# Kernel tuning notes

Hardware: AMD Instinct MI355X
Metric: run time of the kernel (lower is better)

The kernel has to match this reference:

```python
import math
import jax, jax.numpy as jnp
from jax import lax

D_MODEL = 1024
BATCH = 4
SEQ = 4096
DEPTH = 4
DEC_BATCH = 128
DEC_SEQ = 4
PAST_LEN = 2048
PAGE_SIZE = 128

N_MIXERS = 3
N_A = (DEPTH + 2) // 3
N_B = (DEPTH + 1) // 3
N_C = DEPTH // 3
DEEPNORM_ALPHA = (2 * DEPTH) ** 0.25
DEEPNORM_BETA = (8 * DEPTH) ** -0.25
LN_EPS = 1e-5
NORM_EPS = 1e-6
D_FF = 2816
PLE_DIM = 256
A_CHUNK = 128
A_INNER = 2 * D_MODEL
A_GROUPS = 16
A_GROUP_DIM = A_INNER // A_GROUPS
GDN_H = 8
GDN_DK = D_MODEL // GDN_H
GDN_DV = D_MODEL // GDN_H
GDN_WK = GDN_H * GDN_DK
GDN_WV = GDN_H * GDN_DV
GDN_QKV = 2 * GDN_WK + GDN_WV
GDN_PROJ = GDN_QKV + GDN_WV + 2 * GDN_H
GDN_CONV = 4
GDN_CHUNK = 64
NSA_H = 16
NSA_DH = D_MODEL // NSA_H
NSA_G = 4
NSA_HG = NSA_H // NSA_G
NSA_L_CMP = 32
NSA_L_SLC = 64
NSA_CMP_PER_SLC = NSA_L_SLC // NSA_L_CMP
NSA_N_SEL = 16
NSA_WINDOW = 512
NSA_WIN_QBLK = 128
NSA_SEL_ROWS = 128
NSA_CMP_HID = 256
NSA_Q = NSA_H * NSA_DH
NSA_KV = NSA_G * NSA_DH
NSA_PROJ = NSA_Q + 6 * NSA_KV + 3 * NSA_H
NSA_FORCE = 100.0
NEG_INF = -1e30
NUM_BUCKETS = 32
MAX_DISTANCE = 128


def layer_norm(x, g, b):
    xf = x.astype(jnp.float32)
    mu = xf.mean(-1, keepdims=True)
    var = jnp.square(xf - mu).mean(-1, keepdims=True)
    y = (xf - mu) * lax.rsqrt(var + LN_EPS) * g.astype(jnp.float32) + b.astype(jnp.float32)
    return y.astype(x.dtype)


def rms_norm(x, g):
    xf = x.astype(jnp.float32)
    return xf * lax.rsqrt(jnp.square(xf).mean(-1, keepdims=True) + NORM_EPS) * g.astype(jnp.float32)


def l2_normalize(x):
    xf = x.astype(jnp.float32)
    return (xf * lax.rsqrt(jnp.square(xf).sum(-1, keepdims=True) + NORM_EPS)).astype(x.dtype)


def post_norm(x, y, g, b):
    return layer_norm(DEEPNORM_ALPHA * x + y, g, b)


def swiglu(x, w_up, w_down):
    a, b = jnp.split(x @ w_up, 2, axis=-1)
    return (jax.nn.silu(a) * b) @ w_down


def masked_softmax(logits, mask, axis=-1):
    p = jax.nn.softmax(jnp.where(mask, logits, NEG_INF), axis=axis)
    return jnp.where(mask, p, 0.0)


def t5_bucket(dist):
    n = jnp.maximum(dist, 0)
    max_exact = NUM_BUCKETS // 2
    nf = jnp.maximum(n, 1).astype(jnp.float32)
    large = max_exact + (jnp.log(nf / max_exact) / math.log(MAX_DISTANCE / max_exact)
                         * (NUM_BUCKETS - max_exact)).astype(jnp.int32)
    large = jnp.minimum(large, NUM_BUCKETS - 1)
    return jnp.where(n < max_exact, n, large)


def t5_bias(tab, dist):
    return tab.astype(jnp.float32)[t5_bucket(dist)]


def chunk_mlp_mixer(x, w_in, ln_g, ln_b, w_s, b_s, w_out):
    B, T, _ = x.shape
    h = jax.nn.gelu(x @ w_in)
    u, v = h[..., :A_INNER], h[..., A_INNER:]
    v = layer_norm(v, ln_g, ln_b)
    n_chunks = -(-T // A_CHUNK)
    vb = jnp.pad(v, ((0, 0), (0, n_chunks * A_CHUNK - T), (0, 0)))
    vb = vb.reshape(B, n_chunks, A_CHUNK, A_GROUPS, A_GROUP_DIM)
    causal = jnp.tril(jnp.ones((A_CHUNK, A_CHUNK), bool))
    w_causal = jnp.where(causal, w_s, 0.0)
    s = jnp.einsum('gts,bnsgd->bntgd', w_causal, vb) + b_s.T[:, :, None]
    s = s.reshape(B, n_chunks * A_CHUNK, A_INNER)[:, :T]
    return (u * s) @ w_out, v


def gated_delta_chunked(q, k, v, g, beta, s0):
    B, T, H, _ = q.shape
    DV = v.shape[-1]
    C = min(GDN_CHUNK, T)
    n = -(-T // C)
    pad = n * C - T

    def blocks(a):
        a = jnp.pad(a, [(0, 0), (0, pad)] + [(0, 0)] * (a.ndim - 2))
        a = a.reshape((B, n, C) + a.shape[2:])
        return jnp.moveaxis(a, (1, 3), (0, 2)).astype(jnp.float32)

    qc, kc, vc, gc, bc = blocks(q), blocks(k), blocks(v), blocks(g), blocks(beta)
    gcum = jnp.cumsum(gc, axis=-1)
    incl = jnp.tril(jnp.ones((C, C), bool))
    strict = jnp.tril(jnp.ones((C, C), bool), -1)
    diff = gcum[..., :, None] - gcum[..., None, :]
    decay = jnp.where(incl, jnp.exp(jnp.where(incl, diff, 0.0)), 0.0)
    kbeta = kc * bc[..., None]
    a_mat = jnp.where(strict, jnp.einsum('nbhid,nbhjd->nbhij', kbeta, kc) * decay, 0.0)
    eye = jnp.eye(C, dtype=jnp.float32)
    t_inv = lax.linalg.triangular_solve(a_mat + eye, jnp.broadcast_to(eye, a_mat.shape),
                                        left_side=True, lower=True, unit_diagonal=True)
    u = t_inv @ (vc * bc[..., None])
    w = t_inv @ (kbeta * jnp.exp(gcum)[..., None])
    qk = jnp.where(incl, jnp.einsum('nbhid,nbhjd->nbhij', qc, kc) * decay, 0.0)

    def step(s, inp):
        q_i, k_i, u_i, w_i, g_i, qk_i = inp
        v_new = u_i - w_i @ s
        o_i = (q_i * jnp.exp(g_i)[..., None]) @ s + qk_i @ v_new
        g_last = g_i[..., -1:]
        s = s * jnp.exp(g_last)[..., None] + jnp.einsum(
            'bhcd,bhce->bhde', k_i * jnp.exp(g_last - g_i)[..., None], v_new)
        return s, o_i

    s_final, o = lax.scan(step, s0.astype(jnp.float32), (qc, kc, u, w, gcum, qk))
    o = jnp.moveaxis(o, (0, 2), (1, 3)).reshape(B, n * C, H, DV)[:, :T]
    return o, s_final.astype(s0.dtype)


def gated_deltanet_mixer(x, conv_buf, s0, w_in, conv_w, a_log, dt_bias, norm_g, w_out):
    B, T, _ = x.shape
    proj = x @ w_in
    qkv = proj[..., :GDN_QKV]
    z = proj[..., GDN_QKV:GDN_QKV + GDN_WV]
    b_logit = proj[..., GDN_QKV + GDN_WV:GDN_QKV + GDN_WV + GDN_H]
    a_logit = proj[..., GDN_QKV + GDN_WV + GDN_H:]
    xc = jnp.concatenate([conv_buf.astype(qkv.dtype), qkv], axis=1)
    conv = xc[:, 0:T] * conv_w[0]
    for j in range(1, GDN_CONV):
        conv = conv + xc[:, j:j + T] * conv_w[j]
    qkv = jax.nn.silu(conv)
    new_buf = xc[:, -(GDN_CONV - 1):]
    q = l2_normalize(qkv[..., :GDN_WK].reshape(B, T, GDN_H, GDN_DK)) * (GDN_DK ** -0.5)
    k = l2_normalize(qkv[..., GDN_WK:2 * GDN_WK].reshape(B, T, GDN_H, GDN_DK))
    v = qkv[..., 2 * GDN_WK:].reshape(B, T, GDN_H, GDN_DV)
    beta = jax.nn.sigmoid(b_logit)
    g = -jnp.exp(a_log) * jax.nn.softplus(a_logit + dt_bias)
    o, s_new = gated_delta_chunked(q, k, v, g, beta, s0)
    o = rms_norm(o, norm_g) * jax.nn.silu(z.reshape(B, T, GDN_H, GDN_DV)).astype(jnp.float32)
    return o.astype(x.dtype).reshape(B, T, GDN_WV) @ w_out, new_buf, s_new


def nsa_compress(rows, pe, w1, w2):
    B, Tk, G, dh = rows.shape
    n_cmp = Tk // NSA_L_CMP
    blk = rows[:, :n_cmp * NSA_L_CMP].reshape(B, n_cmp, NSA_L_CMP, G, dh) + pe[:, None, :]
    flat = jnp.swapaxes(blk, 2, 3).reshape(B, n_cmp, G, NSA_L_CMP * dh)
    return jax.nn.gelu(flat @ w1) @ w2


def nsa_compressed_attn(q, q_pos, k_cmp, v_cmp, tab):
    B, T, H, dh = q.shape
    n_cmp = k_cmp.shape[1]
    qg = q.reshape(B, T, NSA_G, NSA_HG, dh)
    s = jnp.einsum('btghd,bngd->bghtn', qg, k_cmp).astype(jnp.float32) * (dh ** -0.5)
    blk_end = jnp.arange(n_cmp) * NSA_L_CMP + NSA_L_CMP - 1
    dist = q_pos[:, None] - blk_end[None, :]
    bias = t5_bias(tab, dist).reshape(T, n_cmp, NSA_G, NSA_HG).transpose(2, 3, 0, 1)
    p = masked_softmax(s + bias, dist >= 0)
    o = jnp.einsum('bghtn,bngd->btghd', p.astype(v_cmp.dtype), v_cmp).reshape(B, T, H, dh)
    return o, p


def nsa_select_blocks(p_cmp, q_pos, n_keys):
    n_slc = -(-n_keys // NSA_L_SLC)
    ps = p_cmp.sum(axis=2)
    ps = jnp.pad(ps, ((0, 0), (0, 0), (0, 0), (0, n_slc * NSA_CMP_PER_SLC - ps.shape[-1])))
    ps = ps.reshape(ps.shape[:3] + (n_slc, NSA_CMP_PER_SLC)).sum(-1)
    j = jnp.arange(n_slc)[None, :]
    jq = (q_pos // NSA_L_SLC)[:, None]
    forced = (j == 0) | (j == jq) | (j == jq - 1)
    score = jnp.where(forced, NSA_FORCE, jnp.where(j > jq, -1.0, ps))
    _, idx = lax.top_k(score, min(NSA_N_SEL, n_slc))
    return idx


def nsa_selected_attn(q, q_pos, k_slc, v_slc, blk_idx, tab):
    B, T, H, dh = q.shape
    Tk = k_slc.shape[1]
    n_slc = -(-Tk // NSA_L_SLC)
    n_sel = blk_idx.shape[-1]

    def to_blocks(a):
        a = jnp.pad(a, ((0, 0), (0, n_slc * NSA_L_SLC - Tk), (0, 0), (0, 0)))
        return a.reshape(B, n_slc, NSA_L_SLC, NSA_G, dh).transpose(0, 3, 1, 2, 4)

    kb, vb = to_blocks(k_slc), to_blocks(v_slc)
    N = B * T
    n_steps = -(-N // NSA_SEL_ROWS)
# ... rest of the reference not shown
```

## Files before the change

kernel.hip:

```cpp
#include <hip/hip_runtime.h>
#include <cstdio>
#include <cstdint>
namespace pg8 {
#define PG8_LAS __attribute__((address_space(3)))
typedef unsigned short bf16_t;
typedef short bf16x8 __attribute__((ext_vector_type(8)));
typedef float f32x4 __attribute__((ext_vector_type(4)));
typedef unsigned u32x4 __attribute__((ext_vector_type(4)));
constexpr int BM = 256, BK = 64, HALF = 128, HTB = HALF * BK * 2  , STAGE_BYTES = 8 * HTB, NXCD = 8, WGM = 8;

__host__ __device__ __forceinline__ int lds_byte(int r, int c) { const int st = (r >> 4) * 2 + (c >> 5), rr = r & 15, cc = c & 31, ob = rr * 64 + cc * 2; return st * 1024 + (ob ^ (((ob >> 9) & 1) << 5)); }
__host__ __device__ __forceinline__ void stage_rc(int b, int& R, int& C) { const int st = b / 1024, sb = b % 1024, swz = sb ^ (((sb >> 9) & 1) << 5); R = (st >> 1) * 16 + swz / 64; C = (st & 1) * 32 + (swz % 64) / 2; }
__host__ __device__ __forceinline__ int perm32(int rho) { const int n = rho >> 4, i = rho & 15; return 8 * (i >> 2) + 4 * n + (i & 3); }

struct Unit { int pm, pn; };
struct Gemm { const bf16_t* A; const bf16_t* Bt; int M, N, K; };

struct StaticOrder {
    int nM, nN, nwg, G, c;
    __host__ __device__ void init(int M, int N, int G_, int c_) { nM = M / BM; nN = N / BM; nwg = nM * nN; G = G_; c = c_; }
    __host__ __device__ bool next(int i, Unit& u) const {
        const long L = (long)i * G + c; if (L >= nwg) return false;
        int wgid = (int)L; { const int q = nwg / NXCD, r = nwg % NXCD, xcd = wgid % NXCD, off = wgid / NXCD; wgid = (xcd < r ? xcd * (q + 1) : r * (q + 1) + (xcd - r) * q) + off; }
        const int nig = WGM * nN, gid = wgid / nig, fm = gid * WGM, gsz = (nM - fm) < WGM ? (nM - fm) : WGM;
// ... 221 lines not shown
#undef PG8_SB
#undef PG8_STAGE
#undef PG8_LDA
#undef PG8_LDB
#undef PG8_MMA
#undef PG8_WAIT_V
#undef PG8_WAIT_L
#undef PG8_BAR
#undef PG8_SCHED
}
}
constexpr int NWAVES = 8;
constexpr int MP = 16384, MS = 512, M = 16896, D = 1024, DFF = 2816, PLE = 256, SEQ = 4096, NB = 4, DB = 128, DSQ = 4;
constexpr int NBIN = 4352, NBIN_REAL = 4112, NCIN = 2816, NCIN_REAL = 2608;
constexpr int CMP_ROWS = 34816;
constexpr float ALPHA = 1.681792830507429f, LN_EPS = 1e-5f, NORM_EPS = 1e-6f;
constexpr size_t O_YP = 0, O_YS = 16777216, O_AV = 17301504, O_GSP = 19398656, O_GCP = 19922944, O_GSS = 19959808, O_GCS = 36737024,
                 O_KVP = 37916672, O_WINP = 54693888, O_KVS = 55742464, O_WINS = 56266752, O_END = 56528896;
constexpr size_t CTL_BYTES = 1u << 20;
constexpr size_t SZ_WUP = (size_t)5632 * 1024 * 2, SZ_WDN = (size_t)1024 * 2816 * 2, SZ_WG = (size_t)1024 * 1024 * 2, SZ_WP = (size_t)1024 * 256 * 2,
                 SZ_WAIN = (size_t)4096 * 1024 * 2, SZ_WAOUT = (size_t)1024 * 2048 * 2, SZ_WBIN = (size_t)NBIN * 1024 * 2, SZ_WCIN = (size_t)NCIN * 1024 * 2, SZ_WC1 = (size_t)256 * 2048 * 2;
constexpr size_t WS_WUP = CTL_BYTES, WS_WDN = WS_WUP + 8 * SZ_WUP, WS_WG = WS_WDN + 8 * SZ_WDN, WS_WP = WS_WG + 4 * SZ_WG, WS_WAIN = WS_WP + 4 * SZ_WP, WS_WAOUT = WS_WAIN + 2 * SZ_WAIN,
                 WS_WBIN = WS_WAOUT + 2 * SZ_WAOUT, WS_WBOUT = WS_WBIN + SZ_WBIN, WS_WCIN = WS_WBOUT + SZ_WG, WS_WCOUT = WS_WCIN + SZ_WCIN, WS_WC1 = WS_WCOUT + SZ_WG;
constexpr size_t WS_X = WS_WC1 + 2 * SZ_WC1;
constexpr size_t WS_XN = WS_X + (size_t)M * 1024 * 4;
constexpr size_t WS_XNB = WS_XN + (size_t)M * 1024 * 2;
constexpr size_t WS_PRE = WS_XNB + (size_t)M * 1024 * 2;
constexpr size_t WS_H = WS_PRE + (size_t)M * 1024 * 4;
constexpr size_t WS_PBF = WS_H + (size_t)M * 2816 * 2;
constexpr size_t WS_PP = WS_PBF + (size_t)4 * M * 256 * 2;
constexpr size_t WS_MIX = WS_PP + (size_t)4 * M * 1024 * 4;
constexpr size_t WA_U = WS_MIX, WA_V = WA_U + (size_t)M * 2048 * 2, WA_US = WA_V + (size_t)M * 2048 * 4, WA_ST = WA_US + (size_t)M * 2048 * 2, WA_END = WA_ST + (size_t)M * 8;
constexpr size_t GUNITS = 2048;
constexpr size_t WB_PROJ = WS_MIX, WB_W = WB_PROJ + (size_t)M * NBIN * 4, WB_U = WB_W + GUNITS * 64 * 128 * 4, WB_QG = WB_U + GUNITS * 64 * 128 * 4, WB_KD = WB_QG + GUNITS * 64 * 128 * 4,
                 WB_QK = WB_KD + GUNITS * 64 * 128 * 4, WB_EG = WB_QK + GUNITS * 64 * 64 * 4, WB_O = WB_EG + 65536, WB_OG = WB_O + (size_t)M * 1024 * 4, WB_END = WB_OG + (size_t)M * 1024 * 2;
constexpr size_t WC_PROJ = WS_MIX, WC_ACMP = WC_PROJ + (size_t)M * NCIN * 4, WC_HC = WC_ACMP + (size_t)2 * CMP_ROWS * 2048 * 2, WC_KCV = WC_HC + (size_t)2 * CMP_ROWS * 256 * 2,
                 WC_OA = WC_KCV + (size_t)2 * CMP_ROWS * 64 * 4, WC_KSB = WC_OA + (size_t)M * 1024 * 2, WC_VST = WC_KSB + (size_t)16 * SEQ * 64 * 2, WC_KWB = WC_VST + (size_t)16 * SEQ * 64 * 2, WC_VWT = WC_KWB + (size_t)16 * SEQ * 64 * 2,
                 WC_KCB = WC_VWT + (size_t)16 * SEQ * 64 * 2, WC_VCT = WC_KCB + (size_t)16 * 128 * 64 * 2, WC_END = WC_VCT + (size_t)16 * 128 * 64 * 2;
constexpr size_t WS_END = (WB_END > WC_END ? (WB_END > WA_END ? WB_END : WA_END) : (WC_END > WA_END ? WC_END : WA_END));
static_assert(WS_X % 256 == 0 && WS_MIX % 256 == 0 && WB_W % 256 == 0 && WC_ACMP % 256 == 0, "alignment");
constexpr int CW_TMO = 0, CW_BAR = 4096;
constexpr int LDS_BYTES = 147456, MISC_OFF = LDS_BYTES - 512;

#define GAS __attribute__((address_space(1)))
#define LAS __attribute__((address_space(3)))
typedef unsigned short bf16;
typedef float f32x4 __attribute__((ext_vector_type(4)));
typedef float f32x2 __attribute__((ext_vector_type(2)));
typedef unsigned u32x2 __attribute__((ext_vector_type(2)));
typedef unsigned u32x4 __attribute__((ext_vector_type(4)));
#define LDS_WAIT() asm volatile("s_waitcnt lgkmcnt(0)" ::: "memory")
__device__ __forceinline__ unsigned f2bf(float f) { unsigned u = __builtin_bit_cast(unsigned, f); return (u + 0x7fffu + ((u >> 16) & 1u)) >> 16; }
__device__ __forceinline__ unsigned pk2(float lo, float hi) { return f2bf(lo) | (f2bf(hi) << 16); }
__device__ __forceinline__ float bf2f(bf16 b) { return __builtin_bit_cast(float, ((unsigned)b) << 16); }
__device__ __forceinline__ float wave_sum(float v) {
#pragma unroll
    for (int o = 1; o < 64; o <<= 1) v += __shfl_xor(v, o);
    return v;
}
__device__ __forceinline__ float wave_max(float v) {
#pragma unroll
    for (int o = 1; o < 64; o <<= 1) v = fmaxf(v, __shfl_xor(v, o));
    return v;
}
__device__ __forceinline__ float sigmoid_f(float x) { return 1.0f / (1.0f + __expf(-x)); }
__device__ __forceinline__ float siluf(float x) { return x * sigmoid_f(x); }
__device__ __forceinline__ float readlane_f(float v, int k) { return __builtin_bit_cast(float, __builtin_amdgcn_readlane(__builtin_bit_cast(int, v), k)); }
typedef short bf16x8_t __attribute__((ext_vector_type(8)));
#define MFMA16(a, b, cc) __builtin_amdgcn_mfma_f32_16x16x32_bf16((a), (b), (cc), 0, 0, 0)
#define XB_TMO      128
#define XB_XCNT(j)  (256  + 64 * (j))
#define XB_XSUB(j)  (1280 + 64 * (j))
#define XB_XGEN(j)  (2304 + 64 * (j))
#define XB_TOP      3328
#define XB_TOPGEN   3392
#define XCD_BAR_WORDS 3456
// ... 78 lines not shown
        if (n < N) { u32x4 o; o.x = pk2(s[0 * 33], s[1 * 33]); o.y = pk2(s[2 * 33], s[3 * 33]); o.z = pk2(s[4 * 33], s[5 * 33]); o.w = pk2(s[6 * 33], s[7 * 33]);
            int drow = n; if (mode == 1) { const int half = n >= DFF ? 1 : 0, idx = n - half * DFF; drow = (idx >> 7) * 256 + half * 128 + (idx & 127); }
            *(u32x4*)(WT + (size_t)drow * K + k0 + 8 * cch) = o; } }
    LDS_WAIT(); asm volatile("" ::: "memory");
}
__device__ __forceinline__ void prologue_phase(const Ctx& c) {
    LAS float* scr = (LAS float*)(c.lds + c.wave * 16384);
    constexpr int IT_UP = 16 * 176, IT_DN = 44 * 32, IT_G = 16 * 32, IT_P = 4 * 32, IT_AIN = 16 * 128, IT_AOUT = 32 * 32, IT_BIN = 16 * 129, IT_CIN = 16 * 82, IT_C1 = 32 * 8;
    constexpr int NIT = 8 * IT_UP + 8 * IT_DN + 4 * IT_G + 4 * IT_P + 2 * IT_AIN + 2 * IT_AOUT + IT_BIN + IT_G + IT_CIN + IT_G + 2 * IT_C1;
    for (int it = c.gw; it < NIT; it += c.NGW) {
        int r = it, mi;
        if (r < 8 * IT_UP) { mi = r / IT_UP; tr_item(c.in[I_WUP] + (size_t)mi * 1024 * 5632, 1024, 5632, WSB(WS_WUP + mi * SZ_WUP), 1, scr, r - mi * IT_UP, c.lane); continue; } r -= 8 * IT_UP;
        if (r < 8 * IT_DN) { mi = r / IT_DN; tr_item(c.in[I_WDN] + (size_t)mi * 2816 * 1024, 2816, 1024, WSB(WS_WDN + mi * SZ_WDN), 0, scr, r - mi * IT_DN, c.lane); continue; } r -= 8 * IT_DN;
        if (r < 4 * IT_G) { mi = r / IT_G; tr_item(c.in[I_WG] + (size_t)mi * 1024 * 1024, 1024, 1024, WSB(WS_WG + mi * SZ_WG), 0, scr, r - mi * IT_G, c.lane); continue; } r -= 4 * IT_G;
        if (r < 4 * IT_P) { mi = r / IT_P; tr_item(c.in[I_WPJ] + (size_t)mi * 256 * 1024, 256, 1024, WSB(WS_WP + mi * SZ_WP), 0, scr, r - mi * IT_P, c.lane); continue; } r -= 4 * IT_P;
        if (r < 2 * IT_AIN) { mi = r / IT_AIN; tr_item(c.in[I_AWIN] + (size_t)mi * 1024 * 4096, 1024, 4096, WSB(WS_WAIN + mi * SZ_WAIN), 0, scr, r - mi * IT_AIN, c.lane); continue; } r -= 2 * IT_AIN;
        if (r < 2 * IT_AOUT) { mi = r / IT_AOUT; tr_item(c.in[I_AWOUT] + (size_t)mi * 2048 * 1024, 2048, 1024, WSB(WS_WAOUT + mi * SZ_WAOUT), 0, scr, r - mi * IT_AOUT, c.lane); continue; } r -= 2 * IT_AOUT;
        if (r < IT_BIN) { tr_item(c.in[I_BWIN], 1024, NBIN_REAL, WSB(WS_WBIN), 0, scr, r, c.lane); continue; } r -= IT_BIN;
        if (r < IT_G) { tr_item(c.in[I_BWOUT], 1024, 1024, WSB(WS_WBOUT), 0, scr, r, c.lane); continue; } r -= IT_G;
        if (r < IT_CIN) { tr_item(c.in[I_CWIN_W], 1024, NCIN_REAL, WSB(WS_WCIN), 0, scr, r, c.lane); continue; } r -= IT_CIN;
        if (r < IT_G) { tr_item(c.in[I_CWOUT], 1024, 1024, WSB(WS_WCOUT), 0, scr, r, c.lane); continue; } r -= IT_G;
        mi = r / IT_C1; tr_item(c.in[I_CW1] + (size_t)mi * 2048 * 256, 2048, 256, WSB(WS_WC1 + mi * SZ_WC1), 0, scr, r - mi * IT_C1, c.lane);
    }
    for (int r = c.gw; r < (NBIN - NBIN_REAL) + (NCIN - NCIN_REAL); r += c.NGW) {
        bf16* row = r < (NBIN - NBIN_REAL) ? WSB(WS_WBIN) + (size_t)(NBIN_REAL + r) * 1024 : WSB(WS_WCIN) + (size_t)(NCIN_REAL + r - (NBIN - NBIN_REAL)) * 1024;
        const u32x4 z = {0u, 0u, 0u, 0u}; *(u32x4*)(row + c.lane * 8) = z; *(u32x4*)(row + 512 + c.lane * 8) = z; }
    for (int row = c.gw; row < M; row += c.NGW) {
        const float* src = row < MP ? c.in[I_XP] + (size_t)row * 1024 : c.in[I_XS] + (size_t)(row - MP) * 1024;
        float* xd = WSF(WS_X) + (size_t)row * 1024; bf16* xn = WSB(WS_XNB) + (size_t)row * 1024;
#pragma unroll
        for (int j = 0; j < 4; ++j) { const f32x4 v = *((const f32x4*)src + c.lane + 64 * j); *((f32x4*)xd + c.lane + 64 * j) = v; u32x2 w; w.x = pk2(v.x, v.y); w.y = pk2(v.z, v.w); *((u32x2*)xn + c.lane + 64 * j) = w; }
    }
    for (int r = c.gw; r < 4 * M; r += c.NGW) {
        const int l = r / M, row = r - l * M;
        const float* src = row < MP ? c.in[I_PP] + ((size_t)l * MP + row) * 256 : c.in[I_PS] + ((size_t)l * MS + (row - MP)) * 256;
        const f32x4 v = *((const f32x4*)src + c.lane); u32x2 w; w.x = pk2(v.x, v.y); w.y = pk2(v.z, v.w); *((u32x2*)(WSB(WS_PBF) + (size_t)r * 256) + c.lane) = w;
    }
}
__device__ __forceinline__ void ln_phase(const Ctx& c, const float* g, const float* b) {
    f32x4 gv[4], bv[4];
#pragma unroll
    for (int j = 0; j < 4; ++j) { gv[j] = *((const f32x4*)g + c.lane + 64 * j); bv[j] = *((const f32x4*)b + c.lane + 64 * j); }
    for (int row = c.gw; row < M; row += c.NGW) {
        const f32x4* p = (const f32x4*)(WSF(WS_PRE) + (size_t)row * 1024) + c.lane;
        f32x4 v[4]; float s = 0.f;
#pragma unroll
// ... 5 lines not shown
        float* xd = WSF(WS_X) + (size_t)row * 1024; bf16* xn = WSB(WS_XN) + (size_t)row * 1024;
#pragma unroll
        for (int j = 0; j < 4; ++j) { const f32x4 y = v[j] * rstd * gv[j] + bv[j]; *((f32x4*)xd + c.lane + 64 * j) = y; u32x2 w; w.x = pk2(y.x, y.y); w.y = pk2(y.z, y.w); *((u32x2*)xn + c.lane + 64 * j) = w; }
    }
}
__device__ __forceinline__ void a_stats_phase(const Ctx& c, int ia) {
    const float* lg = c.in[I_ALNG] + ia * 2048; const float* lb = c.in[I_ALNB] + ia * 2048;
    for (int row = c.gw; row < M; row += c.NGW) {
        const f32x4* p = (const f32x4*)(WSF(WA_V) + (size_t)row * 2048) + c.lane;
        f32x4 v[8]; float s = 0.f;
#pragma unroll
        for (int j = 0; j < 8; ++j) { v[j] = p[64 * j]; s += (v[j].x + v[j].y) + (v[j].z + v[j].w); }
        const float mean = wave_sum(s) * (1.f / 2048.f); float s2 = 0.f;
#pragma unroll
        for (int j = 0; j < 8; ++j) { v[j] = v[j] - mean; s2 += (v[j].x * v[j].x + v[j].y * v[j].y) + (v[j].z * v[j].z + v[j].w * v[j].w); }
        const float rstd = 1.f / sqrtf(wave_sum(s2) * (1.f / 2048.f) + LN_EPS);
        if (c.lane == 0) { WSF(WA_ST)[2 * row] = mean; WSF(WA_ST)[2 * row + 1] = rstd; }
        if (row >= MP) { float* o = c.out + O_AV + ((size_t)ia * MS + (row - MP)) * 2048;
#pragma unroll
            for (int j = 0; j < 8; ++j) { const f32x4 gg = *((const f32x4*)lg + c.lane + 64 * j), bb = *((const f32x4*)lb + c.lane + 64 * j); *((f32x4*)o + c.lane + 64 * j) = v[j] * rstd * gg + bb; } }
    }
}
__device__ __forceinline__ void a_sgu_phase(const Ctx& c, int ia) {
    LAS float* vn = (LAS float*)c.lds;
    LAS float* wT = vn + 128 * 128;
    const float* ws = c.in[I_AWS] + (size_t)ia * 16 * 128 * 128; const float* bs = c.in[I_ABS] + ia * 16 * 128;
    const float* lg = c.in[I_ALNG] + ia * 2048; const float* lb = c.in[I_ALNB] + ia * 2048;
    const float* V = WSF(WA_V); const float* ST = WSF(WA_ST); const bf16* U = WSB(WA_U); bf16* US = WSB(WA_US);
    for (int unit = blockIdx.x; unit < 2048 + DB; unit += c.G) {
        if (unit < 2048) {
            const int g = unit & 15, n = (unit >> 4) & 31, b = unit >> 9, rowbase = b * SEQ + n * 128;
            __syncthreads();
            for (int idx = c.tid; idx < 4096; idx += 512) { const int s = idx >> 5, c4 = idx & 31, row = rowbase + s;
                const f32x4 v = *(const f32x4*)(V + (size_t)row * 2048 + g * 128 + c4 * 4); const float mean = ST[2 * row], rstd = ST[2 * row + 1];
                const f32x4 gg = *(const f32x4*)(lg + g * 128 + c4 * 4), bb = *(const f32x4*)(lb + g * 128 + c4 * 4);
                *(LAS f32x4*)(vn + s * 128 + c4 * 4) = (v - mean) * rstd * gg + bb; }
            for (int idx = c.tid; idx < 4096; idx += 512) { const int t = idx >> 5, s4 = idx & 31; const f32x4 w = *(const f32x4*)(ws + ((size_t)g * 128 + t) * 128 + s4 * 4); const int pt = (t & 3) * 32 + (t >> 2);
#pragma unroll
                for (int k = 0; k < 4; ++k) { const int s = 4 * s4 + k; wT[s * 128 + pt] = (s <= t) ? w[k] : 0.f; } }
            __syncthreads();
            const int d = c.tid & 127, tq = c.tid >> 7;
            float acc[32];
#pragma unroll
            for (int i = 0; i < 32; ++i) acc[i] = 0.f;
            for (int s = 0; s < 128; ++s) { const float v = vn[s * 128 + d];
#pragma unroll
                for (int i4 = 0; i4 < 8; ++i4) { const f32x4 w4 = *(const LAS f32x4*)(wT + s * 128 + tq * 32 + 4 * i4);
                    acc[4 * i4 + 0] += w4.x * v; acc[4 * i4 + 1] += w4.y * v; acc[4 * i4 + 2] += w4.z * v; acc[4 * i4 + 3] += w4.w * v; } }
#pragma unroll
            for (int i = 0; i < 32; ++i) { const int t = tq + 4 * i; const size_t o = (size_t)(rowbase + t) * 2048 + g * 128 + d;
                US[o] = (bf16)f2bf((acc[i] + bs[g * 128 + t]) * bf2f(U[o])); }
        } else {
            const int sb = unit - 2048, c0 = c.tid * 4, g = c0 >> 7;
            const f32x4 gg = *(const f32x4*)(lg + c0), bb = *(const f32x4*)(lb + c0);
            f32x4 vnr[4];
#pragma unroll
            for (int t = 0; t < 4; ++t) { const int row = MP + 4 * sb + t; const f32x4 v = *(const f32x4*)(V + (size_t)row * 2048 + c0); vnr[t] = (v - ST[2 * row]) * ST[2 * row + 1] * gg + bb; }
#pragma unroll
            for (int t = 0; t < 4; ++t) { const int row = MP + 4 * sb + t; f32x4 sv = {0.f, 0.f, 0.f, 0.f};
#pragma unroll
                for (int s = 0; s <= t; ++s) sv += vnr[s] * ws[((size_t)g * 128 + t) * 128 + s];
                sv += bs[g * 128 + t];
                const u32x2 uu = *(const u32x2*)(U + (size_t)row * 2048 + c0);
                f32x4 y; y.x = sv.x * bf2f((bf16)(uu.x & 0xffff)); y.y = sv.y * bf2f((bf16)(uu.x >> 16)); y.z = sv.z * bf2f((bf16)(uu.y & 0xffff)); y.w = sv.w * bf2f((bf16)(uu.y >> 16));
                u32x2 w; w.x = pk2(y.x, y.y); w.y = pk2(y.z, y.w); *(u32x2*)(US + (size_t)row * 2048 + c0) = w; }
        }
    }
}
__device__ __forceinline__ void gdn_prep_phase(const Ctx& c) {
    const float* PJ = WSF(WB_PROJ); const float* cw = c.in[I_BCONV]; const float* alog = c.in[I_BALOG]; const float* dtb = c.in[I_BDT];
    bf16* GW = WSB(WB_W); float* GUT = WSF(WB_U); bf16* GQG = WSB(WB_QG); bf16* GKDT = WSB(WB_KD); bf16* GQK = WSB(WB_QK); float* GEG = WSF(WB_EG);
    for (int unit = blockIdx.x; unit < 2048 + 1024; unit += c.G) {
        __syncthreads();
        LAS float* lb = (LAS float*)c.lds; asm volatile("" : "+v"(lb));
        LAS float* kf = lb; LAS float* vf = kf + 64 * 129; LAS float* Am = vf + 64 * 129; LAS float* gc = Am + 64 * 64; LAS float* bt = gc + 64;
        LAS bf16* kb = (LAS bf16*)(bt + 64); LAS bf16* qb = kb + 64 * 136;
        if (unit < 2048) {
            const int ci = unit & 63, h = (unit >> 6) & 7, b = unit >> 9, rb = b * SEQ + ci * 64;
            if (c.tid < 64) { const size_t row = rb + c.tid; const float bl = PJ[row * NBIN + 4096 + h], al = PJ[row * NBIN + 4104 + h];
                const float x = al + dtb[h]; const float sp = x > 20.f ? x : log1pf(expf(x)); float g = -expf(alog[h]) * sp;
#pragma unroll
                for (int o = 1; o < 64; o <<= 1) { const float t = __shfl_up(g, o); if (c.lane >= o) g += t; }
                gc[c.tid] = g; bt[c.tid] = sigmoid_f(bl); }
            __syncthreads();
#pragma unroll 1
            for (int i = 0; i < 8; ++i) { const int tk = c.wave * 8 + i, tabs = ci * 64 + tk; const size_t row = rb + tk;
#pragma unroll
                for (int part = 0; part < 3; ++part) { const int ch = part * 1024 + h * 128 + 2 * c.lane; float a0 = 0.f, a1 = 0.f;
#pragma unroll
                    for (int j = 0; j < 4; ++j) { if (tabs - 3 + j >= 0) { const f32x2 x = *(const f32x2*)(PJ + (row - 3 + j) * NBIN + ch); const f32x2 w = *(const f32x2*)(cw + j * 3072 + ch); a0 += x.x * w.x; a1 += x.y * w.y; } }
                    a0 = siluf(a0); a1 = siluf(a1);
                    if (part < 2) { const float ss = wave_sum(a0 * a0 + a1 * a1); const float sc = (1.f / sqrtf(ss + NORM_EPS)) * (part == 0 ? 0.08838834764831845f : 1.f); a0 *= sc; a1 *= sc; }
                    if (part == 0) { *(LAS unsigned*)(qb + tk * 136 + 2 * c.lane) = pk2(a0, a1); const float eg = expf(gc[tk]); *(unsigned*)(GQG + (size_t)unit * 8192 + tk * 128 + 2 * c.lane) = pk2(a0 * eg, a1 * eg); }
                    else if (part == 1) { *(LAS unsigned*)(kb + tk * 136 + 2 * c.lane) = pk2(a0, a1); kf[tk * 129 + 2 * c.lane] = a0; kf[tk * 129 + 2 * c.lane + 1] = a1; }
                    else { vf[tk * 129 + 2 * c.lane] = a0; vf[tk * 129 + 2 * c.lane + 1] = a1; } } }
            __syncthreads();
            { const int fr = c.lane & 15, rq = c.lane >> 4;
#pragma unroll 1
              for (int bi = c.wave; bi < 16; bi += 8) {
                  const int mbj = bi < 10 ? (bi == 0 ? 0 : bi == 1 ? 0 : bi == 2 ? 1 : bi == 3 ? 0 : bi == 4 ? 1 : bi == 5 ? 2 : bi == 6 ? 0 : bi == 7 ? 1 : bi == 8 ? 2 : 3) : (bi == 10 ? 1 : bi == 11 ? 2 : bi == 12 ? 3 : bi == 13 ? 2 : bi == 14 ? 3 : 3);
                  const int nbi = bi < 10 ? (bi == 0 ? 0 : bi <= 2 ? 1 : bi <= 5 ? 2 : 3) : (bi <= 12 ? 0 : bi <= 14 ? 1 : 2);
                  const int i = 16 * nbi + fr, j0 = 16 * mbj + 4 * rq;
                  f32x4 akk = {0.f, 0.f, 0.f, 0.f}, aqk = {0.f, 0.f, 0.f, 0.f};
                  if (bi < 10) {
#pragma unroll
                      for (int ks = 0; ks < 4; ++ks) { const bf16x8_t xk = *(const LAS bf16x8_t*)(kb + (16 * mbj + fr) * 136 + 32 * ks + 8 * rq), yk = *(const LAS bf16x8_t*)(kb + i * 136 + 32 * ks + 8 * rq), yq = *(const LAS bf16x8_t*)(qb + i * 136 + 32 * ks + 8 * rq);
                          akk = MFMA16(xk, yk, akk); aqk = MFMA16(xk, yq, aqk); } }
                  const float gi = gc[i], bi_ = bt[i]; f32x4 av, qv;
#pragma unroll
                  for (int r = 0; r < 4; ++r) { const int j = j0 + r; const float dec = (i >= j) ? expf(gi - gc[j]) : 0.f; av[r] = (i > j) ? bi_ * akk[r] * dec : 0.f; qv[r] = (i >= j) ? aqk[r] * dec : 0.f; }
                  *(LAS f32x4*)(Am + i * 64 + j0) = av; u32x2 wv; wv.x = pk2(qv[0], qv[1]); wv.y = pk2(qv[2], qv[3]); *(u32x2*)(GQK + ((size_t)unit * 64 + i) * 64 + j0) = wv; } }
            __syncthreads();
            if (c.tid < 256) { const bool isw = c.tid >= 128; const int cc = c.tid & 127; float x[64];
#pragma unroll
                for (int i = 0; i < 64; ++i) x[i] = 0.f;
#pragma unroll
                for (int i = 0; i < 64; ++i) { float r = isw ? kf[i * 129 + cc] * bt[i] * expf(gc[i]) : vf[i * 129 + cc] * bt[i];
#pragma unroll
// ... 472 lines not shown
    if (slot == 8) return false;
    if (s != 1) return false;
    if (kind == 0) return slot <= 2; if (kind == 1) return slot <= 3; return true;
}

#ifndef PROBE
#define PROBE 0
#endif
#define TW(cls, ...) do { __VA_ARGS__; if (PROBE == (cls)) { __VA_ARGS__; } } while (0)
#define IN(k) (lo <= (k) && (k) < hi)
#define SEAM(k) do { if (IN(k) && (k) + 1 < hi) xcd_barrier(bar); } while (0)
template <int L, int S> __device__ __forceinline__ void run_sub(const Ctx& c, const XcdBarrier& bar, const int lo, const int hi) {
    constexpr int kind = (L == 1) ? 1 : (L == 2 ? 2 : 0), ia = (L == 3) ? 1 : 0, base = 2 + (3 * L + S) * PH_PER_SUB;
    LAS unsigned char* ring = c.lds;
    if (IN(base)) {
        if constexpr (S != 1) { constexpr int j = S >> 1; pg8::Gemm g{S == 0 ? WSB(WS_XNB) : WSB(WS_XN), WSB(WS_WUP + (size_t)(2 * L + j) * SZ_WUP), M, 5632, 1024}; pg8::StaticOrder So; So.init(M, 5632, c.G, (int)blockIdx.x);
            pg8::EpiGate E{WSB(WS_H), DFF}; TW(1, pg8::gemm_phase<pg8::EpiGate, pg8::StaticOrder, true, true>(ring, g, So, E)); }
        else if constexpr (kind == 0) { pg8::Gemm g{WSB(WS_XN), WSB(WS_WAIN + (size_t)ia * SZ_WAIN), M, 4096, 1024}; pg8::StaticOrder So; So.init(M, 4096, c.G, (int)blockIdx.x);
            pg8::EpiAin E{WSB(WA_U), WSF(WA_V)}; TW(1, pg8::gemm_phase<pg8::EpiAin, pg8::StaticOrder, true, true>(ring, g, So, E)); }
        else { constexpr int N = kind == 1 ? NBIN : NCIN; pg8::Gemm g{WSB(WS_XN), kind == 1 ? WSB(WS_WBIN) : WSB(WS_WCIN), M, N, 1024}; pg8::StaticOrder So; So.init(M, N, c.G, (int)blockIdx.x);
            pg8::EpiF32 E{WSF(WS_MIX), N}; TW(1, pg8::gemm_phase<pg8::EpiF32, pg8::StaticOrder, true, true>(ring, g, So, E)); }
    } SEAM(base);
    if constexpr (S == 1) {
        if (IN(base + 1)) { if constexpr (kind == 0) TW(3, a_stats_phase(c, ia)); else if constexpr (kind == 1) TW(3, gdn_prep_phase(c)); else TW(3, nsa_prep_phase(c)); } SEAM(base + 1);
        if (IN(base + 2)) { if constexpr (kind == 0) TW(3, a_sgu_phase(c, ia)); else if constexpr (kind == 1) TW(3, gdn_scan_phase(c));
            else {
                { pg8::Gemm g{WSB(WC_ACMP), WSB(WS_WC1), CMP_ROWS, 256, 2048}; pg8::StaticOrder So; So.init(CMP_ROWS, 256, c.G, (int)blockIdx.x);
                  pg8::EpiCmp E{WSB(WC_HC)}; TW(1, pg8::gemm_phase<pg8::EpiCmp, pg8::StaticOrder, true, true>(ring, g, So, E)); }
                { pg8::Gemm g{WSB(WC_ACMP) + (size_t)CMP_ROWS * 2048, WSB(WS_WC1 + SZ_WC1), CMP_ROWS, 256, 2048}; pg8::StaticOrder So; So.init(CMP_ROWS, 256, c.G, (int)((blockIdx.x + 128u) % (unsigned)c.G));
                  pg8::EpiCmp E{WSB(WC_HC) + (size_t)CMP_ROWS * 256}; TW(1, pg8::gemm_phase<pg8::EpiCmp, pg8::StaticOrder, true, true>(ring, g, So, E)); } } } SEAM(base + 2);
        if constexpr (kind != 0) { if (IN(base + 3)) { if constexpr (kind == 1) TW(3, gdn_post_phase(c)); else TW(3, nsa_cmp2_phase(c)); } SEAM(base + 3); }
        if constexpr (kind == 2) { if (IN(base + 4)) TW(2, nsa_attn_prompt_phase(c); nsa_attn_phase(c, 65536)); SEAM(base + 4); }
    }
    if (IN(base + 5)) {
        const bf16* A; const bf16* Bt; int K; float sc;
        if constexpr (S != 1) { A = WSB(WS_H); Bt = WSB(WS_WDN + (size_t)(2 * L + (S >> 1)) * SZ_WDN); K = DFF; sc = 0.5f; }
        else if constexpr (kind == 0) { A = WSB(WA_US); Bt = WSB(WS_WAOUT + (size_t)ia * SZ_WAOUT); K = 2048; sc = 1.f; }
        else if constexpr (kind == 1) { A = WSB(WB_OG); Bt = WSB(WS_WBOUT); K = 1024; sc = 1.f; }
        else { A = WSB(WC_OA); Bt = WSB(WS_WCOUT); K = 1024; sc = 1.f; }
        pg8::Gemm g{A, Bt, M, 1024, K}; pg8::StaticOrder So; So.init(M, 1024, c.G, (int)blockIdx.x);
        pg8::EpiResid E{WSF(WS_X), WSF(WS_PRE), ALPHA, sc}; TW(1, pg8::gemm_phase<pg8::EpiResid, pg8::StaticOrder, true, true>(ring, g, So, E));
    } SEAM(base + 5);
    if (IN(base + 6)) { TW(3, ln_phase(c, c.in[I_LNG] + (size_t)(3 * L + S) * 1024, c.in[I_LNB] + (size_t)(3 * L + S) * 1024)); } SEAM(base + 6);
    if constexpr (S == 2) { if (IN(base + 7)) { pg8::Gemm g{WSB(WS_XN), WSB(WS_WG + (size_t)L * SZ_WG), M, 1024, 1024}; pg8::StaticOrder So; So.init(M, 1024, c.G, (int)blockIdx.x);
            pg8::EpiPle E{WSF(WS_X), WSF(WS_PP) + (size_t)L * M * 1024, WSB(WS_XNB), L == 3 ? c.out : nullptr}; pg8::gemm_phase<pg8::EpiPle, pg8::StaticOrder, true, true>(ring, g, So, E); } SEAM(base + 7); }
}
template <int l> __device__ __forceinline__ void ple_proj(const Ctx& c) {
    pg8::Gemm g{WSB(WS_PBF) + (size_t)l * M * 256, WSB(WS_WP + l * SZ_WP), M, 1024, 256}; pg8::StaticOrder So; So.init(M, 1024, c.G, (int)blockIdx.x);
    pg8::EpiF32 E{WSF(WS_PP) + (size_t)l * M * 1024, 1024}; TW(1, pg8::gemm_phase<pg8::EpiF32, pg8::StaticOrder, true, true>(c.lds, g, So, E));
}
__global__ void __launch_bounds__(NWAVES * 64, 2) fwd(Args args) {
    extern __shared__ __attribute__((aligned(16))) unsigned char lds_raw[];
    Ctx c; c.lds = (LAS unsigned char*)lds_raw; c.ws = args.ws; c.out = args.out; c.in = args.in;
    c.tid = threadIdx.x; c.lane = c.tid & 63; c.wave = __builtin_amdgcn_readfirstlane(c.tid >> 6); c.G = gridDim.x; c.gw = blockIdx.x * NWAVES + c.wave; c.NGW = c.G * NWAVES;
    volatile LAS unsigned* MISC = (volatile LAS unsigned*)(c.lds + MISC_OFF);
    for (int u = c.tid; u < 128; u += NWAVES * 64) MISC[u] = 0u;
    __syncthreads();
    unsigned* ctl = (unsigned*)c.ws;
    XcdBarrier bar = xcd_barrier_post(ctl + CW_BAR + args.bli * XCD_BAR_WORDS, MISC + 8);
    const int lo = args.ph_lo, hi = args.ph_hi;
    if (IN(0)) { TW(3, prologue_phase(c)); } SEAM(0);
    if (IN(1)) { ple_proj<0>(c); ple_proj<1>(c); ple_proj<2>(c); ple_proj<3>(c); } SEAM(1);
    run_sub<0, 0>(c, bar, lo, hi); run_sub<0, 1>(c, bar, lo, hi); run_sub<0, 2>(c, bar, lo, hi);
    run_sub<1, 0>(c, bar, lo, hi); run_sub<1, 1>(c, bar, lo, hi); run_sub<1, 2>(c, bar, lo, hi);
    run_sub<2, 0>(c, bar, lo, hi); run_sub<2, 1>(c, bar, lo, hi); run_sub<2, 2>(c, bar, lo, hi);
    run_sub<3, 0>(c, bar, lo, hi); run_sub<3, 1>(c, bar, lo, hi); run_sub<3, 2>(c, bar, lo, hi);
}
#undef IN
#undef SEAM

#ifndef ONE_LAUNCH
#define ONE_LAUNCH 1
#endif
extern "C" void kernel_launch(void* const* d_in, const int* in_sizes, int n_in, void* d_out, int out_size, void* d_ws, size_t ws_size, hipStream_t stream) {
    static int grid = 0;
    if (grid == 0) {
        if (n_in != N_IN || (size_t)out_size != O_END || ws_size < WS_END) { fprintf(stderr, "kernel_launch: unexpected problem: n_in %d out %d ws %zu (need %zu)\n", n_in, out_size, ws_size, (size_t)WS_END); grid = -1; return; }
        int dev = 0, cus = 0, per_cu = 0;
        if (hipGetDevice(&dev) != hipSuccess || hipDeviceGetAttribute(&cus, hipDeviceAttributeMultiprocessorCount, dev) != hipSuccess) { grid = -1; return; }
        if (hipFuncSetAttribute((const void*)fwd, hipFuncAttributeMaxDynamicSharedMemorySize, LDS_BYTES) != hipSuccess) { fprintf(stderr, "kernel_launch: hipFuncSetAttribute failed\n"); grid = -1; return; }
        if (hipOccupancyMaxActiveBlocksPerMultiprocessor(&per_cu, (const void*)fwd, NWAVES * 64, LDS_BYTES) != hipSuccess || per_cu < 1) fprintf(stderr, "kernel_launch: occupancy query says %d\n", per_cu);
        (void)hipGetLastError();
        grid = cus;
    }
// ... 14 lines not shown
```

Before: 8.278 ms.

## Move gMLP spatial gating to bf16 MFMA with premasked weights and register-reused conv loads

The per-chunk causal spatial gating product in the gMLP mixer moves from scalar fp32 FMAs over LDS to bf16 16x16x32 MFMA tiles. The prologue now builds causally masked bf16 copies of the spatial weights in a new workspace region, and each wave loads its weight fragments straight into registers while skipping tiles that are zero. Other changes: pk2 uses the hardware bf16 conversion, and the GDN short-conv prep keeps an 11-row window of inputs and weights in registers instead of reloading overlapping rows for every token. Timing-tag ids are renumbered, and nsa_attn_phase now sits outside the IN() guard. The trade-off is bf16 rounding of the normalised v rows and the weights where fp32 was used before, plus extra registers.

After: 7.495 ms. 9.5% less time.

```diff
diff --git a/kernel.hip b/kernel.hip
--- a/kernel.hip
+++ b/kernel.hip
@@ -267,7 +267,8 @@
                  SZ_WAIN = (size_t)4096 * 1024 * 2, SZ_WAOUT = (size_t)1024 * 2048 * 2, SZ_WBIN = (size_t)NBIN * 1024 * 2, SZ_WCIN = (size_t)NCIN * 1024 * 2, SZ_WC1 = (size_t)256 * 2048 * 2;
 constexpr size_t WS_WUP = CTL_BYTES, WS_WDN = WS_WUP + 8 * SZ_WUP, WS_WG = WS_WDN + 8 * SZ_WDN, WS_WP = WS_WG + 4 * SZ_WG, WS_WAIN = WS_WP + 4 * SZ_WP, WS_WAOUT = WS_WAIN + 2 * SZ_WAIN,
                  WS_WBIN = WS_WAOUT + 2 * SZ_WAOUT, WS_WBOUT = WS_WBIN + SZ_WBIN, WS_WCIN = WS_WBOUT + SZ_WG, WS_WCOUT = WS_WCIN + SZ_WCIN, WS_WC1 = WS_WCOUT + SZ_WG;
-constexpr size_t WS_X = WS_WC1 + 2 * SZ_WC1;
+constexpr size_t WS_WSM = WS_WC1 + 2 * SZ_WC1;
+constexpr size_t WS_X = WS_WSM + (size_t)2 * 16 * 128 * 128 * 2;
 constexpr size_t WS_XN = WS_X + (size_t)M * 1024 * 4;
 constexpr size_t WS_XNB = WS_XN + (size_t)M * 1024 * 2;
 constexpr size_t WS_PRE = WS_XNB + (size_t)M * 1024 * 2;
@@ -296,7 +297,8 @@
 typedef unsigned u32x4 __attribute__((ext_vector_type(4)));
 #define LDS_WAIT() asm volatile("s_waitcnt lgkmcnt(0)" ::: "memory")
 __device__ __forceinline__ unsigned f2bf(float f) { unsigned u = __builtin_bit_cast(unsigned, f); return (u + 0x7fffu + ((u >> 16) & 1u)) >> 16; }
-__device__ __forceinline__ unsigned pk2(float lo, float hi) { return f2bf(lo) | (f2bf(hi) << 16); }
+typedef __bf16 hwbf16x2_t __attribute__((ext_vector_type(2)));
+__device__ __forceinline__ unsigned pk2(float lo, float hi) { const f32x2 v = {lo, hi}; const hwbf16x2_t b = __builtin_convertvector(v, hwbf16x2_t); return __builtin_bit_cast(unsigned, b); }
 __device__ __forceinline__ float bf2f(bf16 b) { return __builtin_bit_cast(float, ((unsigned)b) << 16); }
 __device__ __forceinline__ float wave_sum(float v) {
 #pragma unroll
@@ -421,6 +423,8 @@
         if (r < IT_G) { tr_item(c.in[I_CWOUT], 1024, 1024, WSB(WS_WCOUT), 0, scr, r, c.lane); continue; } r -= IT_G;
         mi = r / IT_C1; tr_item(c.in[I_CW1] + (size_t)mi * 2048 * 256, 2048, 256, WSB(WS_WC1 + mi * SZ_WC1), 0, scr, r - mi * IT_C1, c.lane);
     }
+    for (int i4 = c.gw * 64 + c.lane; i4 < 2 * 16 * 128 * 128 / 4; i4 += c.NGW * 64) { const int t = (i4 >> 5) & 127, s0 = (i4 & 31) * 4; const f32x4 w = *((const f32x4*)c.in[I_AWS] + i4);
+        u32x2 o; o.x = pk2(s0 <= t ? w.x : 0.f, s0 + 1 <= t ? w.y : 0.f); o.y = pk2(s0 + 2 <= t ? w.z : 0.f, s0 + 3 <= t ? w.w : 0.f); *((u32x2*)WSB(WS_WSM) + i4) = o; }
     for (int r = c.gw; r < (NBIN - NBIN_REAL) + (NCIN - NCIN_REAL); r += c.NGW) {
         bf16* row = r < (NBIN - NBIN_REAL) ? WSB(WS_WBIN) + (size_t)(NBIN_REAL + r) * 1024 : WSB(WS_WCIN) + (size_t)(NCIN_REAL + r - (NBIN - NBIN_REAL)) * 1024;
         const u32x4 z = {0u, 0u, 0u, 0u}; *(u32x4*)(row + c.lane * 8) = z; *(u32x4*)(row + 512 + c.lane * 8) = z; }
@@ -472,34 +476,45 @@
     }
 }
 __device__ __forceinline__ void a_sgu_phase(const Ctx& c, int ia) {
-    LAS float* vn = (LAS float*)c.lds;
-    LAS float* wT = vn + 128 * 128;
-    const float* ws = c.in[I_AWS] + (size_t)ia * 16 * 128 * 128; const float* bs = c.in[I_ABS] + ia * 16 * 128;
+    const float* ws = c.in[I_AWS] + (size_t)ia * 16 * 128 * 128; const float* bs = c.in[I_ABS] + ia * 16 * 128; const bf16* wsm = WSB(WS_WSM) + (size_t)ia * 16 * 128 * 128;
     const float* lg = c.in[I_ALNG] + ia * 2048; const float* lb = c.in[I_ALNB] + ia * 2048;
     const float* V = WSF(WA_V); const float* ST = WSF(WA_ST); const bf16* U = WSB(WA_U); bf16* US = WSB(WA_US);
     for (int unit = blockIdx.x; unit < 2048 + DB; unit += c.G) {
         if (unit < 2048) {
+            LAS bf16* vt = (LAS bf16*)c.lds; asm volatile("" : "+v"(vt));
             const int g = unit & 15, n = (unit >> 4) & 31, b = unit >> 9, rowbase = b * SEQ + n * 128;
+            const int w = c.wave, fr = c.lane & 15, rq = c.lane >> 4, ta = w >> 1, dh = w & 1;
+            bf16x8_t wf0[2], wf1[4];
+            { const bf16* w0 = wsm + ((size_t)g * 128 + 16 * ta + fr) * 128 + 8 * rq; const bf16* w1 = wsm + ((size_t)g * 128 + 16 * (7 - ta) + fr) * 128 + 8 * rq;
+#pragma unroll
+              for (int ks = 0; ks < 2; ++ks) wf0[ks] = *(const bf16x8_t*)(w0 + 32 * ks);
+#pragma unroll
+              for (int ks = 0; ks < 4; ++ks) wf1[ks] = *(const bf16x8_t*)(w1 + 32 * ks); }
             __syncthreads();
-            for (int idx = c.tid; idx < 4096; idx += 512) { const int s = idx >> 5, c4 = idx & 31, row = rowbase + s;
-                const f32x4 v = *(const f32x4*)(V + (size_t)row * 2048 + g * 128 + c4 * 4); const float mean = ST[2 * row], rstd = ST[2 * row + 1];
-                const f32x4 gg = *(const f32x4*)(lg + g * 128 + c4 * 4), bb = *(const f32x4*)(lb + g * 128 + c4 * 4);
-                *(LAS f32x4*)(vn + s * 128 + c4 * 4) = (v - mean) * rstd * gg + bb; }
-            for (int idx = c.tid; idx < 4096; idx += 512) { const int t = idx >> 5, s4 = idx & 31; const f32x4 w = *(const f32x4*)(ws + ((size_t)g * 128 + t) * 128 + s4 * 4); const int pt = (t & 3) * 32 + (t >> 2);
-#pragma unroll
-                for (int k = 0; k < 4; ++k) { const int s = 4 * s4 + k; wT[s * 128 + pt] = (s <= t) ? w[k] : 0.f; } }
+            { const int d = c.tid & 127, sp = c.tid >> 7; const float gg = lg[g * 128 + d], bb = lb[g * 128 + d];
+#pragma unroll 4
+              for (int k = 0; k < 16; ++k) { const int s = 2 * (sp + 4 * k); const size_t r0 = rowbase + s;
+                  const float v0 = (V[r0 * 2048 + g * 128 + d] - ST[2 * r0]) * ST[2 * r0 + 1] * gg + bb, v1 = (V[(r0 + 1) * 2048 + g * 128 + d] - ST[2 * r0 + 2]) * ST[2 * r0 + 3] * gg + bb;
+                  *(LAS unsigned*)(vt + d * 132 + s) = pk2(v0, v1); } }
             __syncthreads();
-            const int d = c.tid & 127, tq = c.tid >> 7;
-            float acc[32];
-#pragma unroll
-            for (int i = 0; i < 32; ++i) acc[i] = 0.f;
-            for (int s = 0; s < 128; ++s) { const float v = vn[s * 128 + d];
-#pragma unroll
-                for (int i4 = 0; i4 < 8; ++i4) { const f32x4 w4 = *(const LAS f32x4*)(wT + s * 128 + tq * 32 + 4 * i4);
-                    acc[4 * i4 + 0] += w4.x * v; acc[4 * i4 + 1] += w4.y * v; acc[4 * i4 + 2] += w4.z * v; acc[4 * i4 + 3] += w4.w * v; } }
-#pragma unroll
-            for (int i = 0; i < 32; ++i) { const int t = tq + 4 * i; const size_t o = (size_t)(rowbase + t) * 2048 + g * 128 + d;
-                US[o] = (bf16)f2bf((acc[i] + bs[g * 128 + t]) * bf2f(U[o])); }
+            f32x4 acc[2][4];
+#pragma unroll
+            for (int e = 0; e < 2; ++e)
+#pragma unroll
+                for (int mb = 0; mb < 4; ++mb) acc[e][mb] = (f32x4){0.f, 0.f, 0.f, 0.f};
+#pragma unroll
+            for (int ks = 0; ks < 4; ++ks) {
+#pragma unroll
+                for (int mb = 0; mb < 4; ++mb) { const LAS bf16* xp = vt + (16 * (4 * dh + mb) + fr) * 132 + 32 * ks + 8 * rq; const u32x2 lo = *(const LAS u32x2*)xp, hi = *(const LAS u32x2*)(xp + 4);
+                    const bf16x8_t xf = __builtin_bit_cast(bf16x8_t, (u32x4){lo.x, lo.y, hi.x, hi.y});
+                    if (ks < 2) { if (2 * ks <= ta) acc[0][mb] = MFMA16(xf, wf0[ks < 2 ? ks : 0], acc[0][mb]); }
+                    if (2 * ks <= 7 - ta) acc[1][mb] = MFMA16(xf, wf1[ks], acc[1][mb]); } }
+#pragma unroll
+            for (int e = 0; e < 2; ++e) { const int t = 16 * (e ? 7 - ta : ta) + fr; const float bias = bs[g * 128 + t]; const size_t o = (size_t)(rowbase + t) * 2048 + g * 128 + 64 * dh + 4 * rq;
+#pragma unroll
+                for (int mb = 0; mb < 4; ++mb) { const u32x2 uu = *(const u32x2*)(U + o + 16 * mb); const f32x4 sv = acc[e][mb] + bias;
+                    u32x2 wv; wv.x = pk2(sv.x * bf2f((bf16)(uu.x & 0xffff)), sv.y * bf2f((bf16)(uu.x >> 16))); wv.y = pk2(sv.z * bf2f((bf16)(uu.y & 0xffff)), sv.w * bf2f((bf16)(uu.y >> 16)));
+                    *(u32x2*)(US + o + 16 * mb) = wv; } }
         } else {
             const int sb = unit - 2048, c0 = c.tid * 4, g = c0 >> 7;
             const f32x4 gg = *(const f32x4*)(lg + c0), bb = *(const f32x4*)(lb + c0);
@@ -533,17 +548,25 @@
                 for (int o = 1; o < 64; o <<= 1) { const float t = __shfl_up(g, o); if (c.lane >= o) g += t; }
                 gc[c.tid] = g; bt[c.tid] = sigmoid_f(bl); }
             __syncthreads();
-#pragma unroll 1
-            for (int i = 0; i < 8; ++i) { const int tk = c.wave * 8 + i, tabs = ci * 64 + tk; const size_t row = rb + tk;
-#pragma unroll
-                for (int part = 0; part < 3; ++part) { const int ch = part * 1024 + h * 128 + 2 * c.lane; float a0 = 0.f, a1 = 0.f;
-#pragma unroll
-                    for (int j = 0; j < 4; ++j) { if (tabs - 3 + j >= 0) { const f32x2 x = *(const f32x2*)(PJ + (row - 3 + j) * NBIN + ch); const f32x2 w = *(const f32x2*)(cw + j * 3072 + ch); a0 += x.x * w.x; a1 += x.y * w.y; } }
-                    a0 = siluf(a0); a1 = siluf(a1);
-                    if (part < 2) { const float ss = wave_sum(a0 * a0 + a1 * a1); const float sc = (1.f / sqrtf(ss + NORM_EPS)) * (part == 0 ? 0.08838834764831845f : 1.f); a0 *= sc; a1 *= sc; }
-                    if (part == 0) { *(LAS unsigned*)(qb + tk * 136 + 2 * c.lane) = pk2(a0, a1); const float eg = expf(gc[tk]); *(unsigned*)(GQG + (size_t)unit * 8192 + tk * 128 + 2 * c.lane) = pk2(a0 * eg, a1 * eg); }
-                    else if (part == 1) { *(LAS unsigned*)(kb + tk * 136 + 2 * c.lane) = pk2(a0, a1); kf[tk * 129 + 2 * c.lane] = a0; kf[tk * 129 + 2 * c.lane + 1] = a1; }
-                    else { vf[tk * 129 + 2 * c.lane] = a0; vf[tk * 129 + 2 * c.lane + 1] = a1; } } }
+            { const int tk0 = c.wave * 8, tabs0 = ci * 64 + tk0; const size_t row0 = rb + tk0;
+              f32x2 xr[3][11], wv[3][4];
+#pragma unroll
+              for (int part = 0; part < 3; ++part) { const int ch = part * 1024 + h * 128 + 2 * c.lane;
+#pragma unroll
+                  for (int j = 0; j < 4; ++j) wv[part][j] = *(const f32x2*)(cw + j * 3072 + ch);
+#pragma unroll
+                  for (int r = 0; r < 11; ++r) xr[part][r] = (tabs0 - 3 + r >= 0) ? *(const f32x2*)(PJ + (row0 + r - 3) * NBIN + ch) : (f32x2){0.f, 0.f}; }
+#pragma unroll
+              for (int i = 0; i < 8; ++i) { const int tk = tk0 + i;
+#pragma unroll
+                  for (int part = 0; part < 3; ++part) { float a0 = 0.f, a1 = 0.f;
+#pragma unroll
+                      for (int j = 0; j < 4; ++j) { a0 += xr[part][i + j].x * wv[part][j].x; a1 += xr[part][i + j].y * wv[part][j].y; }
+                      a0 = siluf(a0); a1 = siluf(a1);
+                      if (part < 2) { const float ss = wave_sum(a0 * a0 + a1 * a1); const float sc = (1.f / sqrtf(ss + NORM_EPS)) * (part == 0 ? 0.08838834764831845f : 1.f); a0 *= sc; a1 *= sc; }
+                      if (part == 0) { *(LAS unsigned*)(qb + tk * 136 + 2 * c.lane) = pk2(a0, a1); const float eg = expf(gc[tk]); *(unsigned*)(GQG + (size_t)unit * 8192 + tk * 128 + 2 * c.lane) = pk2(a0 * eg, a1 * eg); }
+                      else if (part == 1) { *(LAS unsigned*)(kb + tk * 136 + 2 * c.lane) = pk2(a0, a1); kf[tk * 129 + 2 * c.lane] = a0; kf[tk * 129 + 2 * c.lane + 1] = a1; }
+                      else { vf[tk * 129 + 2 * c.lane] = a0; vf[tk * 129 + 2 * c.lane + 1] = a1; } } } }
             __syncthreads();
             { const int fr = c.lane & 15, rq = c.lane >> 4;
 #pragma unroll 1
@@ -1062,15 +1085,15 @@
             pg8::EpiF32 E{WSF(WS_MIX), N}; TW(1, pg8::gemm_phase<pg8::EpiF32, pg8::StaticOrder, true, true>(ring, g, So, E)); }
     } SEAM(base);
     if constexpr (S == 1) {
-        if (IN(base + 1)) { if constexpr (kind == 0) TW(3, a_stats_phase(c, ia)); else if constexpr (kind == 1) TW(3, gdn_prep_phase(c)); else TW(3, nsa_prep_phase(c)); } SEAM(base + 1);
-        if (IN(base + 2)) { if constexpr (kind == 0) TW(3, a_sgu_phase(c, ia)); else if constexpr (kind == 1) TW(3, gdn_scan_phase(c));
+        if (IN(base + 1)) { if constexpr (kind == 0) TW(4, a_stats_phase(c, ia)); else if constexpr (kind == 1) TW(6, gdn_prep_phase(c)); else TW(9, nsa_prep_phase(c)); } SEAM(base + 1);
+        if (IN(base + 2)) { if constexpr (kind == 0) TW(5, a_sgu_phase(c, ia)); else if constexpr (kind == 1) TW(7, gdn_scan_phase(c));
             else {
                 { pg8::Gemm g{WSB(WC_ACMP), WSB(WS_WC1), CMP_ROWS, 256, 2048}; pg8::StaticOrder So; So.init(CMP_ROWS, 256, c.G, (int)blockIdx.x);
                   pg8::EpiCmp E{WSB(WC_HC)}; TW(1, pg8::gemm_phase<pg8::EpiCmp, pg8::StaticOrder, true, true>(ring, g, So, E)); }
                 { pg8::Gemm g{WSB(WC_ACMP) + (size_t)CMP_ROWS * 2048, WSB(WS_WC1 + SZ_WC1), CMP_ROWS, 256, 2048}; pg8::StaticOrder So; So.init(CMP_ROWS, 256, c.G, (int)((blockIdx.x + 128u) % (unsigned)c.G));
                   pg8::EpiCmp E{WSB(WC_HC) + (size_t)CMP_ROWS * 256}; TW(1, pg8::gemm_phase<pg8::EpiCmp, pg8::StaticOrder, true, true>(ring, g, So, E)); } } } SEAM(base + 2);
-        if constexpr (kind != 0) { if (IN(base + 3)) { if constexpr (kind == 1) TW(3, gdn_post_phase(c)); else TW(3, nsa_cmp2_phase(c)); } SEAM(base + 3); }
-        if constexpr (kind == 2) { if (IN(base + 4)) TW(2, nsa_attn_prompt_phase(c); nsa_attn_phase(c, 65536)); SEAM(base + 4); }
+        if constexpr (kind != 0) { if (IN(base + 3)) { if constexpr (kind == 1) TW(8, gdn_post_phase(c)); else TW(10, nsa_cmp2_phase(c)); } SEAM(base + 3); }
+        if constexpr (kind == 2) { if (IN(base + 4)) TW(11, nsa_attn_prompt_phase(c)); TW(12, nsa_attn_phase(c, 65536)); SEAM(base + 4); }
     }
     if (IN(base + 5)) {
         const bf16* A; const bf16* Bt; int K; float sc;
@@ -1099,7 +1122,7 @@
     unsigned* ctl = (unsigned*)c.ws;
     XcdBarrier bar = xcd_barrier_post(ctl + CW_BAR + args.bli * XCD_BAR_WORDS, MISC + 8);
     const int lo = args.ph_lo, hi = args.ph_hi;
-    if (IN(0)) { TW(3, prologue_phase(c)); } SEAM(0);
+    if (IN(0)) { TW(13, prologue_phase(c)); } SEAM(0);
     if (IN(1)) { ple_proj<0>(c); ple_proj<1>(c); ple_proj<2>(c); ple_proj<3>(c); } SEAM(1);
     run_sub<0, 0>(c, bar, lo, hi); run_sub<0, 1>(c, bar, lo, hi); run_sub<0, 2>(c, bar, lo, hi);
     run_sub<1, 0>(c, bar, lo, hi); run_sub<1, 1>(c, bar, lo, hi); run_sub<1, 2>(c, bar, lo, hi);
```
